# Performance work log

Measured on AMD Instinct MI355X. Metric: run time of the kernel, lower is better.

Reference implementation:

```python
"""Two layers of a hybrid decoder trunk with parallel head groups (Hymba-style).

Each layer applies two sandwich-normalised, adaLN-modulated sub-layers:
  1. token mixing: one combined input projection whose columns are split into
     (a) sliding-window GQA with learned per-head attention sinks and partial
         rotary (first quarter of each head dim), window 128, banded blocks;
     (b) a causal multi-scale pooling mixer (trailing means over 2/4/8/16
         positions minus the token, per-group linear map, per-channel scale);
     head-group outputs are concatenated and passed through one output projection.
  2. channel mixing: dense SwiGLU FFN.

Inputs:  x (BATCH, SEQ, D_MODEL) float32, c (BATCH, D_MODEL) float32,
         positions (BATCH, SEQ) int32, plus per-layer parameters stacked on a
         leading DEPTH axis.
Output:  (BATCH, SEQ, D_MODEL) residual stream after DEPTH layers.
"""
import jax, jax.numpy as jnp
from jax import lax
import numpy as np

D_MODEL = 1024
BATCH = 8
SEQ = 8192
DEPTH = 2

MIX_WIDTH = D_MODEL
ATTN_WIDTH = MIX_WIDTH // 2
POOL_WIDTH = MIX_WIDTH - ATTN_WIDTH
HEAD_DIM = 64
N_HEADS = ATTN_WIDTH // HEAD_DIM
N_KV_HEADS = 2
GROUP = N_HEADS // N_KV_HEADS
KV_WIDTH = N_KV_HEADS * HEAD_DIM
WINDOW = 128
BLOCK = 128
ROT_DIM = HEAD_DIM // 4
ROPE_THETA = 500000.0
POOL_WINDOWS = (2, 4, 8, 16)
N_POOL_GROUPS = len(POOL_WINDOWS)
POOL_GROUP_WIDTH = POOL_WIDTH // N_POOL_GROUPS
IN_WIDTH = ATTN_WIDTH + 2 * KV_WIDTH + POOL_WIDTH
D_FF = ((int(np.ceil(8 * D_MODEL / 3)) + 255) // 256) * 256
N_MOD = 6
EPS = 1e-6
NEG_INF = -1e30


def rms_norm(x, g):
    xf = x.astype(jnp.float32)
    y = xf * lax.rsqrt(jnp.mean(xf * xf, axis=-1, keepdims=True) + EPS)
    return (y * g.astype(jnp.float32)).astype(x.dtype)


def partial_rotary(t, positions):
    inv_freq = ROPE_THETA ** (-jnp.arange(0, ROT_DIM, 2, dtype=jnp.float32) / ROT_DIM)
    ang = positions.astype(jnp.float32)[:, :, None] * inv_freq
    cos = jnp.cos(ang)[:, :, None, :]
    sin = jnp.sin(ang)[:, :, None, :]
    tf = t.astype(jnp.float32)
    half = ROT_DIM // 2
    t1, t2, rest = tf[..., :half], tf[..., half:ROT_DIM], tf[..., ROT_DIM:]
    rot = jnp.concatenate([t1 * cos - t2 * sin, t2 * cos + t1 * sin, rest], axis=-1)
    return rot.astype(t.dtype)


def sliding_window_attention_with_sinks(q, k, v, sinks):
    B, S = q.shape[0], q.shape[1]
    nb = S // BLOCK
    qb = q.reshape(B, nb, BLOCK, N_KV_HEADS, GROUP, HEAD_DIM)
    kb = k.reshape(B, nb, BLOCK, N_KV_HEADS, HEAD_DIM)
    vb = v.reshape(B, nb, BLOCK, N_KV_HEADS, HEAD_DIM)
    pad = ((0, 0), (1, 0), (0, 0), (0, 0), (0, 0))
    k_cat = jnp.concatenate([jnp.pad(kb, pad)[:, :-1], kb], axis=2)
    v_cat = jnp.concatenate([jnp.pad(vb, pad)[:, :-1], vb], axis=2)
    scores = jnp.einsum("bnqkgd,bnskd->bnkgqs", qb, k_cat).astype(jnp.float32)
    scores = scores * (HEAD_DIM ** -0.5)
    qi = jnp.arange(BLOCK)[:, None]
    kj = jnp.arange(2 * BLOCK)[None, :]
    diff = qi + BLOCK - kj
    blk = jnp.arange(nb)[:, None, None]
    key_abs = blk * BLOCK + kj[None] - BLOCK
    valid = (diff[None] >= 0) & (diff[None] < WINDOW) & (key_abs >= 0)
    scores = jnp.where(valid[None, :, None, None], scores, NEG_INF)
    sink = jnp.broadcast_to(
        sinks.astype(jnp.float32).reshape(1, 1, N_KV_HEADS, GROUP, 1, 1),
        scores.shape[:-1] + (1,))
    probs = jax.nn.softmax(jnp.concatenate([scores, sink], axis=-1), axis=-1)[..., :-1]
    out = jnp.einsum("bnkgqs,bnskd->bnqkgd", probs.astype(v.dtype), v_cat)
    return out.reshape(B, S, N_HEADS * HEAD_DIM)


def causal_pool_mixer(u, pool_w, pool_scale):
    S = u.shape[1]
    t = jnp.arange(S, dtype=jnp.float32)[None, :, None]
    outs = []
    for gi, w in enumerate(POOL_WINDOWS):
        ug = u[..., gi * POOL_GROUP_WIDTH:(gi + 1) * POOL_GROUP_WIDTH].astype(jnp.float32)
        cs = jnp.pad(jnp.cumsum(ug, axis=1), ((0, 0), (1, 0), (0, 0)))
        upper = cs[:, 1:]
        lower = jnp.pad(cs, ((0, 0), (w - 1, 0), (0, 0)))[:, :S]
        count = jnp.minimum(t + 1.0, float(w))
        pooled = (upper - lower) / count - ug
        outs.append(jnp.einsum("bsc,cd->bsd", pooled.astype(u.dtype), pool_w[gi]))
    return jnp.concatenate(outs, axis=-1) * pool_scale


def setup_inputs(seed: int = 0) -> dict:
    key = jax.random.key(seed)
    ks = jax.random.split(key, 20)
    f32 = jnp.float32
    def nrm(k, shape, scale):
        return jax.random.normal(k, shape, f32) * scale
    x = jax.random.normal(ks[0], (BATCH, SEQ, D_MODEL), f32)
    c = jax.random.normal(ks[1], (BATCH, D_MODEL), f32)
    offsets = jax.random.randint(ks[2], (BATCH, 1), 0, 4096, dtype=jnp.int32)
    positions = (offsets + jnp.arange(SEQ, dtype=jnp.int32)[None, :]).astype(jnp.int32)
    return {
        "x": x,
        "c": c,
        "positions": positions,
        "ada_w": nrm(ks[3], (DEPTH, D_MODEL, N_MOD * D_MODEL), D_MODEL ** -0.5),
        "ada_b": nrm(ks[4], (DEPTH, N_MOD * D_MODEL), 0.02),
        "w_in": nrm(ks[5], (DEPTH, D_MODEL, IN_WIDTH), D_MODEL ** -0.5),
        "b_in": nrm(ks[6], (DEPTH, IN_WIDTH), 0.02),
        "sinks": nrm(ks[7], (DEPTH, N_HEADS), 1.0),
        "pool_w": nrm(ks[8], (DEPTH, N_POOL_GROUPS, POOL_GROUP_WIDTH, POOL_GROUP_WIDTH), POOL_GROUP_WIDTH ** -0.5),
        "pool_scale": 1.0 + nrm(ks[9], (DEPTH, POOL_WIDTH), 0.1),
        "w_out": nrm(ks[10], (DEPTH, MIX_WIDTH, D_MODEL), MIX_WIDTH ** -0.5),
        "w_gate": nrm(ks[11], (DEPTH, D_MODEL, D_FF), D_MODEL ** -0.5),
        "w_up": nrm(ks[12], (DEPTH, D_MODEL, D_FF), D_MODEL ** -0.5),
        "w_down": nrm(ks[13], (DEPTH, D_FF, D_MODEL), D_FF ** -0.5),
        "g_pre_mix": 1.0 + nrm(ks[14], (DEPTH, D_MODEL), 0.02),
        "g_post_mix": 1.0 + nrm(ks[15], (DEPTH, D_MODEL), 0.02),
        "g_pre_ffn": 1.0 + nrm(ks[16], (DEPTH, D_MODEL), 0.02),
        "g_post_ffn": 1.0 + nrm(ks[17], (DEPTH, D_MODEL), 0.02),
    }


def reference(x, c, positions, ada_w, ada_b, w_in, b_in, sinks, pool_w, pool_scale,
              w_out, w_gate, w_up, w_down, g_pre_mix, g_post_mix, g_pre_ffn, g_post_ffn):
    B, S = x.shape[0], x.shape[1]
    c_act = jax.nn.silu(c)
    for l in range(DEPTH):
        mod = c_act @ ada_w[l] + ada_b[l]
        shift_m, scale_m, gate_m, shift_f, scale_f, gate_f = [
            m[:, None, :] for m in jnp.split(mod, N_MOD, axis=-1)]

        h = rms_norm(x, g_pre_mix[l]) * (1.0 + scale_m) + shift_m
        proj = h @ w_in[l] + b_in[l]
        q, k, v, u = jnp.split(
            proj, [ATTN_WIDTH, ATTN_WIDTH + KV_WIDTH, ATTN_WIDTH + 2 * KV_WIDTH], axis=-1)
        q = partial_rotary(q.reshape(B, S, N_HEADS, HEAD_DIM), positions)
        k = partial_rotary(k.reshape(B, S, N_KV_HEADS, HEAD_DIM), positions)
        v = v.reshape(B, S, N_KV_HEADS, HEAD_DIM)
        attn_out = sliding_window_attention_with_sinks(q, k, v, sinks[l])
        pool_out = causal_pool_mixer(u, pool_w[l], pool_scale[l])
        mix = jnp.concatenate([attn_out, pool_out], axis=-1) @ w_out[l]
        x = x + gate_m * rms_norm(mix, g_post_mix[l])

        h = rms_norm(x, g_pre_ffn[l]) * (1.0 + scale_f) + shift_f
        f = (jax.nn.silu(h @ w_gate[l]) * (h @ w_up[l])) @ w_down[l]
        x = x + gate_f * rms_norm(f, g_post_ffn[l])
    return x
```

## Files before the change

kernel.hip:

```cpp
#include <hip/hip_runtime.h>
#include <hip/hip_cooperative_groups.h>
#include <cstdio>
#include <cstdint>
namespace cg = cooperative_groups;
#define LAS __attribute__((address_space(3)))
namespace pg8 {
#define PG8_LAS __attribute__((address_space(3)))
typedef unsigned short bf16_t;
typedef short bf16x8 __attribute__((ext_vector_type(8)));
typedef float f32x4 __attribute__((ext_vector_type(4)));
typedef unsigned u32x4 __attribute__((ext_vector_type(4)));
constexpr int BM = 256, BK = 64, HALF = 128, HTB = HALF * BK * 2  , STAGE_BYTES = 8 * HTB, NXCD = 8, WGM = 8;

__host__ __device__ __forceinline__ int lds_byte(int r, int c) { const int st = (r >> 4) * 2 + (c >> 5), rr = r & 15, cc = c & 31, ob = rr * 64 + cc * 2; return st * 1024 + (ob ^ (((ob >> 9) & 1) << 5)); }
__host__ __device__ __forceinline__ void stage_rc(int b, int& R, int& C) { const int st = b / 1024, sb = b % 1024, swz = sb ^ (((sb >> 9) & 1) << 5); R = (st >> 1) * 16 + swz / 64; C = (st & 1) * 32 + (swz % 64) / 2; }
__host__ __device__ __forceinline__ int perm32(int rho) { const int n = rho >> 4, i = rho & 15; return 8 * (i >> 2) + 4 * n + (i & 3); }

struct Unit { int pm, pn; };
struct Gemm { const bf16_t* A; const bf16_t* Bt; int M, N, K; };

struct StaticOrder {
    int nM, nN, nwg, G, c, rev;
    __host__ __device__ void init(int M, int N, int G_, int c_, int rev_ = 0) { nM = M / BM; nN = N / BM; nwg = nM * nN; G = G_; c = c_; rev = rev_; }
    __host__ __device__ bool next(int i, Unit& u) const {
// ... 203 lines not shown
    nloc = mine > 0u ? mine : 1u; nx = cnt > 0u ? cnt : 1u;
}

__device__ __forceinline__ void xcd_barrier(const XcdBarrier& b) {
    asm volatile("s_waitcnt vmcnt(0)" ::: "memory");
    __syncthreads();
    if (threadIdx.x == 0) {
        unsigned* bar = b.bar;
        __builtin_amdgcn_s_waitcnt(0);
        unsigned nloc = b.st[0], nx = b.st[1];
        if (nloc == 0u) { xcd_barrier_complete(bar, b.x, nloc, nx); b.st[0] = nloc; b.st[1] = nx; }
        const unsigned old = xb_add(&bar[XB_XSUB(b.x)], 1u);
        const unsigned gen = old / nloc;
        if (old + 1u == (gen + 1u) * nloc) {
            __builtin_amdgcn_fence(__ATOMIC_RELEASE, "agent");
            asm volatile("s_waitcnt vmcnt(0)" ::: "memory");
            const unsigned og = xb_add(&bar[XB_TOP], 1u);
            const unsigned tg = og / nx;
            if (og + 1u == (tg + 1u) * nx) xb_add(&bar[XB_TOPGEN], 1u);
            else XB_SPIN(xb_ld(&bar[XB_TOPGEN]) == tg, bar);
            __builtin_amdgcn_fence(__ATOMIC_ACQUIRE, "agent");
            xb_add(&bar[XB_XGEN(b.x)], 1u);
            asm volatile("s_waitcnt vmcnt(0)" ::: "memory");
        } else {
            XB_SPIN(xb_ld(&bar[XB_XGEN(b.x)]) == gen, bar);
            __builtin_amdgcn_fence(__ATOMIC_ACQUIRE, "agent");
            asm volatile("s_waitcnt vmcnt(0)" ::: "memory");
        }
    }
    __syncthreads();
}

constexpr int NB = 8, SEQ = 8192, DM = 1024, DEPTH = 2;
constexpr int T = NB * SEQ;
constexpr int INW = 1280, DFF = 2816, NMODW = 6 * DM;
constexpr int KCH = 32;
constexpr float EPS = 1e-6f;
constexpr float LOG2E = 1.4426950408889634f;

#define LAS __attribute__((address_space(3)))
typedef unsigned short bf16;
typedef unsigned v4u __attribute__((ext_vector_type(4)));
typedef unsigned v2u __attribute__((ext_vector_type(2)));
typedef float f32x4 __attribute__((ext_vector_type(4)));
typedef short bf16x8 __attribute__((ext_vector_type(8)));

constexpr size_t MiB = 1u << 20;
constexpr size_t WS_MODP = 640 * MiB;
constexpr size_t WS_MODF = 8 * MiB;
constexpr size_t WS_CS = 9 * MiB;
constexpr size_t WS_W = 16 * MiB, W_LAYER = 24 * MiB;
constexpr size_t W_IN = 0, W_OUT = 3 * MiB, W_GU = 5 * MiB, W_DN = 16 * MiB, W_PW = 22 * MiB;
constexpr size_t WS_H = 64 * MiB;
constexpr size_t WS_MIX = WS_H;
constexpr size_t WS_PROJ = 320 * MiB;
constexpr size_t WS_CONCAT = 480 * MiB;
constexpr size_t WS_ACT = 320 * MiB;
constexpr size_t WS_XA = 672 * MiB;
constexpr size_t WS_XB = 800 * MiB;
constexpr size_t WS_END = 928 * MiB;

constexpr int RING_BYTES = 131072;
constexpr int LDS_BYTES = 147456;

struct Args {
    const float* x; const float* c; const int* pos; const float* ada_w; const float* ada_b; const float* w_in; const float* b_in;
    const float* sinks; const float* pool_w; const float* pool_scale; const float* w_out; const float* w_gate; const float* w_up;
    const float* w_down; const float* g_pre_mix; const float* g_post_mix; const float* g_pre_ffn; const float* g_post_ffn;
    float* out; unsigned char* ws;
};

__device__ __constant__ double c_inv_freq[8] = {1.0, 0.19392274474868576, 0.03760603093086393, 0.007292664737217109,
                                                0.001414213562373095, 0.0002742481756762073, 5.318295896944988e-05, 1.031338537721246e-05};

__device__ __forceinline__ unsigned pk2(float lo, float hi) { return pg8::cvt_pk_bf16(lo, hi); }
__device__ __forceinline__ float bf_lo(unsigned w) { return __uint_as_float(w << 16); }
__device__ __forceinline__ float bf_hi(unsigned w) { return __uint_as_float(w & 0xffff0000u); }
__device__ __forceinline__ float wave_sum(float v) {
#pragma unroll
    for (int o = 1; o < 64; o <<= 1) v += __shfl_xor(v, o);
    return v;
}

namespace pg8 {
struct EpiInProj {
    static constexpr bool PERM = true, AFTER_DRAIN = false;
    bf16_t* O; const float* bias; const float* cs;
    __device__ __forceinline__ void operator()(const f32x4 (&acc)[2][2][4][2], const Unit& u, int wr, int wc, int fr, int fq) const {
        const int row0 = u.pm * BM + wr * 64 + fr; const int colt = u.pn * BM; const int col0 = colt + wc * 32 + 8 * fq;
        f32x4 bv[2][2];
#pragma unroll
        for (int bj = 0; bj < 2; ++bj)
#pragma unroll
            for (int n = 0; n < 2; ++n) bv[bj][n] = *(const f32x4*)(bias + col0 + bj * HALF + 4 * n);
        const bool rot_wave = (colt < 640) && ((wc & 1) == 0);
#pragma unroll
        for (int ai = 0; ai < 2; ++ai)
#pragma unroll
        for (int mh = 0; mh < 2; ++mh) {
            f32x4 cc[2][4];
#pragma unroll
            for (int mm = 0; mm < 2; ++mm)
#pragma unroll
                for (int q = 0; q < 4; ++q) cc[mm][q] = (f32x4){1.f, 1.f, 1.f, 1.f};
            if (rot_wave && fq < 2) {
#pragma unroll
                for (int mm = 0; mm < 2; ++mm) { const float* cr = cs + (size_t)(row0 + ai * HALF + (2 * mh + mm) * 16) * 16;
// ... 73 lines not shown
    const int c = lane & 7;
#pragma unroll
    for (int j = 0; j < 4; ++j) { const int n = (lane >> 3) + 8 * j; const LAS float* s = scr + (8 * c) * 33 + n;
        v4u o; o.x = pk2(s[0 * 33], s[1 * 33]); o.y = pk2(s[2 * 33], s[3 * 33]); o.z = pk2(s[4 * 33], s[5 * 33]); o.w = pk2(s[6 * 33], s[7 * 33]);
        *(v4u*)(WT + (size_t)(drow0 + n) * K + k0 + 8 * c) = o; }
    asm volatile("s_waitcnt lgkmcnt(0)" ::: "memory");
}

__device__ __forceinline__ void prologue(const Args& a, LAS unsigned char* lds) {
    int tid_ = threadIdx.x; asm volatile("" : "+v"(tid_)); const int tid = tid_, lane = tid & 63, wave = tid >> 6;
    unsigned char* ws = a.ws;
    __syncthreads();
    {
        LAS float* sc = (LAS float*)lds;
        for (int i = tid; i < NB * DM; i += 512) { const float v = a.c[i]; sc[i] = v / (1.0f + __expf(-v)); }
        __syncthreads();
        float* modp = (float*)(ws + WS_MODP);
        for (int item = blockIdx.x; item < DEPTH * KCH * 12; item += gridDim.x) {
            const int l = item / (KCH * 12), r = item % (KCH * 12), kc = r / 12, cb = r % 12, n = cb * 512 + tid;
            constexpr int KPI = DM / KCH;
            const float* w = a.ada_w + ((size_t)l * DM + kc * KPI) * NMODW + n;
            float acc[8];
#pragma unroll
            for (int b = 0; b < 8; ++b) acc[b] = 0.f;
#pragma unroll 1
            for (int kh = 0; kh < KPI; kh += 16) {
                float wv[16];
#pragma unroll
                for (int k = 0; k < 16; ++k) wv[k] = __builtin_nontemporal_load(w + (size_t)(kh + k) * NMODW);
#pragma unroll
                for (int k = 0; k < 16; ++k) {
                    const LAS float* sp = sc + kc * KPI + kh + k;
#pragma unroll
                    for (int b = 0; b < 8; ++b) acc[b] += sp[b * DM] * wv[k];
                    if ((k & 3) == 3) asm volatile("" ::: "memory");
                }
            }
#pragma unroll
            for (int b = 0; b < 8; ++b) modp[((size_t)(l * KCH + kc) * 8 + b) * NMODW + n] = acc[b];
        }
        __syncthreads();
    }
    {
        float* cs = (float*)(ws + WS_CS);
        for (int idx = blockIdx.x * 512 + tid; idx < T * 8; idx += gridDim.x * 512) {
            const int row = idx >> 3, j = idx & 7;
            const double rev = (double)a.pos[row] * c_inv_freq[j] * 0.15915494309189535;
            const float fr = (float)(rev - floor(rev));
            cs[(size_t)row * 16 + j] = __builtin_amdgcn_cosf(fr);
            cs[(size_t)row * 16 + 8 + j] = __builtin_amdgcn_sinf(fr);
        }
    }
    {
        LAS float* scr = (LAS float*)(lds + wave * 16384);
        const int gw = blockIdx.x * 8 + wave, ngw = gridDim.x * 8;
        constexpr int I_IN = 16 * 40, I_OUT = 16 * 32, I_G = 16 * 88, I_D = 44 * 32, I_P = 4 * 8;
        constexpr int PER_L = I_IN + I_OUT + 2 * I_G + I_D + I_P;
        for (int it = gw; it < DEPTH * PER_L; it += ngw) {
            const int l = it / PER_L; int r = it % PER_L;
            unsigned char* wl = ws + WS_W + (size_t)l * W_LAYER;
            if (r < I_IN) { const int kb = r / 40, nb = r % 40; transpose_item(a.w_in + (size_t)l * DM * INW, DM, INW, (bf16*)(wl + W_IN), 32 * nb, scr, 64 * kb, 32 * nb, lane); continue; } r -= I_IN;
            if (r < I_OUT) { const int kb = r / 32, nb = r % 32; transpose_item(a.w_out + (size_t)l * DM * DM, DM, DM, (bf16*)(wl + W_OUT), 32 * nb, scr, 64 * kb, 32 * nb, lane); continue; } r -= I_OUT;
            if (r < 2 * I_G) { const int up = r >= I_G; if (up) r -= I_G; const int kb = r / 88, nb = r % 88, n0 = 32 * nb;
                transpose_item((up ? a.w_up : a.w_gate) + (size_t)l * DM * DFF, DM, DFF, (bf16*)(wl + W_GU), 256 * (n0 >> 7) + (n0 & 127) + (up ? 128 : 0), scr, 64 * kb, n0, lane, up ? -0.6931471805599453f : -1.4426950408889634f); continue; } r -= 2 * I_G;
            if (r < I_D) { const int kb = r / 32, nb = r % 32; transpose_item(a.w_down + (size_t)l * DFF * DM, DFF, DM, (bf16*)(wl + W_DN), 32 * nb, scr, 64 * kb, 32 * nb, lane); continue; } r -= I_D;
            { const int gi = r / 8, q = r % 8, kb = q / 4, nb = q % 4;
              transpose_item(a.pool_w + ((size_t)l * 4 + gi) * 128 * 128, 128, 128, (bf16*)(wl + W_PW) + (size_t)gi * 128 * 128, 32 * nb, scr, 64 * kb, 32 * nb, lane); }
        }
    }
}

__device__ __forceinline__ float mod_val(const Args& a, int l, int b, int idx, int col) {
    const float* modp = (const float*)(a.ws + WS_MODP);
    const int n = idx * DM + col;
    float s = a.ada_b[l * NMODW + n];
#pragma unroll
    for (int kc = 0; kc < KCH; ++kc) s += modp[((size_t)(l * KCH + kc) * 8 + b) * NMODW + n];
    return s;
}
__device__ __forceinline__ float mod_fin(const Args& a, int l, int b, int idx, int col) {
    return ((const float*)(a.ws + WS_MODF))[((size_t)(l * 8 + b)) * NMODW + idx * DM + col];
}
__device__ __forceinline__ void mod_finalize(const Args& a) {
    float* modf = (float*)(a.ws + WS_MODF);
    for (int i = blockIdx.x * 512 + threadIdx.x; i < DEPTH * 8 * NMODW; i += gridDim.x * 512) {
        const int l = i / (8 * NMODW), r = i % (8 * NMODW), b = r / NMODW, n = r % NMODW;
        modf[i] = mod_val(a, l, b, n / DM, n % DM);
    }
}
__device__ __forceinline__ void unpack8(const v4u w, float (&f)[8]) {
#pragma unroll
    for (int e = 0; e < 4; ++e) { f[2 * e] = bf_lo(w[e]); f[2 * e + 1] = bf_hi(w[e]); }
}
__device__ __forceinline__ v4u pack8(const float (&f)[8]) { return (v4u){pk2(f[0], f[1]), pk2(f[2], f[3]), pk2(f[4], f[5]), pk2(f[6], f[7])}; }
__device__ __forceinline__ void rowwise_phase(const Args& a, LAS unsigned char* lds, bool from_partials, bool has_y, bool has_h, bool xin_bf, int xout_mode,
        const void* xin, const bf16* y, float* xout, bf16* xoutb, bf16* hout,
        int l_y, int gate_idx, const float* g_post, int l_h, int shift_idx, int scale_idx, const float* g_pre) {
    int tid_ = threadIdx.x; asm volatile("" : "+v"(tid_)); const int tid = tid_, lane = tid & 63, wave = tid >> 6;
    LAS float* vec = (LAS float*)lds;
    for (int tile = blockIdx.x; tile < T / 256; tile += gridDim.x) {
        const int b = tile / (SEQ / 256);
        __syncthreads();
        for (int col = tid; col < DM; col += 512) {
            if (from_partials) {
                if (has_y) vec[col] = mod_val(a, l_y, b, gate_idx, col) * g_post[col];
                if (has_h) { vec[DM + col] = g_pre[col] * (1.0f + mod_val(a, l_h, b, scale_idx, col)); vec[2 * DM + col] = mod_val(a, l_h, b, shift_idx, col); }
            } else {
                if (has_y) vec[col] = mod_fin(a, l_y, b, gate_idx, col) * g_post[col];
                if (has_h) { vec[DM + col] = g_pre[col] * (1.0f + mod_fin(a, l_h, b, scale_idx, col)); vec[2 * DM + col] = mod_fin(a, l_h, b, shift_idx, col); }
            }
        }
        __syncthreads();
#pragma unroll 1
        for (int r = wave * 4; r < 256; r += 32) {
            float v[4][2][8]; v4u yv[4][2];
#pragma unroll
            for (int h = 0; h < 4; ++h)
#pragma unroll
                for (int j = 0; j < 2; ++j) { const size_t off = ((size_t)tile * 256 + r + h) * DM + 8 * lane + 512 * j;
                    if (xin_bf) unpack8(__builtin_nontemporal_load((const v4u*)((const bf16*)xin + off)), v[h][j]);
// ... 18 lines not shown
                        for (int e = 0; e < 8; ++e) v[h][j][e] += gp[e] * (yf[e] * rstd[h]); } }
            }
            if (xout_mode == 1) {
#pragma unroll
                for (int h = 0; h < 4; ++h)
#pragma unroll
                    for (int j = 0; j < 2; ++j) { float* o = xout + ((size_t)tile * 256 + r + h) * DM + 8 * lane + 512 * j;
                        __builtin_nontemporal_store((f32x4){v[h][j][0], v[h][j][1], v[h][j][2], v[h][j][3]}, (f32x4*)o); __builtin_nontemporal_store((f32x4){v[h][j][4], v[h][j][5], v[h][j][6], v[h][j][7]}, (f32x4*)(o + 4)); }
            } else if (xout_mode == 2) {
#pragma unroll
                for (int h = 0; h < 4; ++h)
#pragma unroll
                    for (int j = 0; j < 2; ++j) { const v4u w = pack8(v[h][j]);
                        __builtin_nontemporal_store(w, (v4u*)(xoutb + ((size_t)tile * 256 + r + h) * DM + 8 * lane + 512 * j));
                        unpack8(w, v[h][j]); }
            }
            if (has_h) {
                float rstd[4];
#pragma unroll
                for (int h = 0; h < 4; ++h) { float ss = 0.f;
#pragma unroll
                    for (int j = 0; j < 2; ++j)
#pragma unroll
                        for (int e = 0; e < 8; ++e) ss += v[h][j][e] * v[h][j][e];
                    rstd[h] = __builtin_amdgcn_rsqf(wave_sum(ss) * (1.0f / DM) + EPS); }
#pragma unroll
                for (int j = 0; j < 2; ++j) { const LAS float* gsp = vec + DM + 8 * lane + 512 * j; const LAS float* shp = vec + 2 * DM + 8 * lane + 512 * j;
                    const f32x4 a0 = *(const LAS f32x4*)gsp, a1 = *(const LAS f32x4*)(gsp + 4), b0 = *(const LAS f32x4*)shp, b1 = *(const LAS f32x4*)(shp + 4);
                    const float gs[8] = {a0.x, a0.y, a0.z, a0.w, a1.x, a1.y, a1.z, a1.w}, sh[8] = {b0.x, b0.y, b0.z, b0.w, b1.x, b1.y, b1.z, b1.w};
#pragma unroll
                    for (int h = 0; h < 4; ++h) { float hv[8];
#pragma unroll
                        for (int e = 0; e < 8; ++e) hv[e] = v[h][j][e] * rstd[h] * gs[e] + sh[e];
                        *(v4u*)(hout + ((size_t)tile * 256 + r + h) * DM + 8 * lane + 512 * j) = pack8(hv); } }
            }
        }
    }
}

typedef short v4i16a_t __attribute__((ext_vector_type(4)));
__device__ __forceinline__ v2u lds_tr_a(const LAS bf16* p) { return __builtin_bit_cast(v2u, __builtin_amdgcn_ds_read_tr16_b64_v4i16((LAS v4i16a_t*)p)); }
__device__ __forceinline__ void attn_phase(LAS unsigned char* lds, const bf16* PROJ, bf16* CONCAT, const float* sinks) {
    int tid_ = threadIdx.x; asm volatile("" : "+v"(tid_)); const int tid = tid_, lane = tid & 63, wave = tid >> 6, fr = lane & 15, fq = lane >> 4;
    LAS bf16* Ks = (LAS bf16*)lds;
    LAS bf16* Vs = (LAS bf16*)(lds + 36864);
    v4u kv[4], vv[4];
#define ATT_LOAD_KV(uu) do { const int kh_ = (uu) & 1, n_ = ((uu) >> 1) & 63, b_ = (uu) >> 7; const long rb_ = (long)b_ * SEQ + n_ * 128 - 128; \
        _Pragma("unroll") for (int i = 0; i < 4; ++i) { const int kj = lane + 64 * i; kv[i] = (v4u){0u, 0u, 0u, 0u}; vv[i] = (v4u){0u, 0u, 0u, 0u}; \
            if (n_ > 0 || kj >= 128) { const bf16* p = PROJ + (size_t)(rb_ + kj) * INW + kh_ * 64 + wave * 8; kv[i] = *(const v4u*)(p + 512); vv[i] = *(const v4u*)(p + 640); } } } while (0)
    bf16x8 qf[4][2];
#define ATT_LOAD_Q(uu) do { const int kh_ = (uu) & 1, n_ = ((uu) >> 1) & 63, b_ = (uu) >> 7; const size_t qr_ = (size_t)b_ * SEQ + n_ * 128 + (wave & 1) * 64 + fr; \
        _Pragma("unroll") for (int i = 0; i < 4; ++i) { const bf16* qp = PROJ + (qr_ + 16 * i) * INW + (kh_ * 4 + (wave >> 1)) * 64 + 8 * fq; \
            qf[i][0] = __builtin_nontemporal_load((const bf16x8*)qp); qf[i][1] = __builtin_nontemporal_load((const bf16x8*)(qp + 32)); } } while (0)
    if ((int)blockIdx.x < NB * 64 * 2) { ATT_LOAD_KV((int)blockIdx.x); ATT_LOAD_Q((int)blockIdx.x); }
    for (int u = blockIdx.x; u < NB * 64 * 2; u += gridDim.x) {
        const int kh = u & 1, n = (u >> 1) & 63, b = u >> 7;
        const int g = wave >> 1, h = kh * 4 + g;
        const size_t qrow0 = (size_t)b * SEQ + n * 128 + (wave & 1) * 64 + fr;
#pragma unroll
        for (int i = 0; i < 4; ++i) { const int kj = lane + 64 * i;
            *(LAS v4u*)(Ks + kj * 72 + wave * 8) = kv[i];
            *(LAS v4u*)(Vs + kj * 72 + wave * 8) = vv[i]; }
        __syncthreads();
        if (u + (int)gridDim.x < NB * 64 * 2) ATT_LOAD_KV(u + (int)gridDim.x);
        const float sink = sinks[h];
        const int firstblk = (n == 0);
#pragma unroll
        for (int p = 0; p < 2; ++p) {
            const int q16a = (wave & 1) * 4 + 2 * p, kt0 = q16a;
            f32x4 st[2][10];
            bf16x8 kfr[10][2];
            const LAS bf16* kp0 = Ks + (16 * kt0 + fr) * 72 + 8 * fq;
#define ATT_LDK(t) do { kfr[t][0] = *(const LAS bf16x8*)(kp0 + (t) * 16 * 72); kfr[t][1] = *(const LAS bf16x8*)(kp0 + (t) * 16 * 72 + 32); } while (0)
            ATT_LDK(0);
#pragma unroll
            for (int t = 0; t < 10; ++t) {
                if (t + 1 < 10) ATT_LDK(t + 1);
#pragma unroll
                for (int x = 0; x < 2; ++x) {
                    if (x + 8 - t == 9 || x + 8 - t == -1) { st[x][t] = (f32x4){-1e30f, -1e30f, -1e30f, -1e30f}; continue; }
                    f32x4 acc = (f32x4){0.f, 0.f, 0.f, 0.f};
                    acc = __builtin_amdgcn_mfma_f32_16x16x32_bf16(kfr[t][0], qf[2 * p + x][0], acc, 0, 0, 0);
                    acc = __builtin_amdgcn_mfma_f32_16x16x32_bf16(kfr[t][1], qf[2 * p + x][1], acc, 0, 0, 0);
                    st[x][t] = acc;
                }
            }
#undef ATT_LDK
            float inv[2];
#pragma unroll
            for (int x = 0; x < 2; ++x) {
                float mx = -1e30f;
#pragma unroll
                for (int t = 0; t < 10; ++t) {
                    const int D = x + 8 - t;
                    if (D == 9 || D == -1) continue;
                    const bool tile_off = firstblk && (kt0 + t < 8);
#pragma unroll
                    for (int r = 0; r < 4; ++r) { const int dl = fr - 4 * fq - r;
                        bool valid = !tile_off;
                        if (D == 8) valid = valid && (dl < 0);
                        if (D == 0) valid = valid && (dl >= 0);
                        const float sv = valid ? st[x][t][r] : -1e30f; st[x][t][r] = sv; mx = fmaxf(mx, sv); }
                }
                mx = fmaxf(mx, __shfl_xor(mx, 16)); mx = fmaxf(mx, __shfl_xor(mx, 32)); mx = fmaxf(mx, sink);
                const float mb = mx * LOG2E;
                float lsum = 0.f;
#pragma unroll
                for (int t = 0; t < 10; ++t) {
                    const int D = x + 8 - t;
                    if (D == 9 || D == -1) { st[x][t] = (f32x4){0.f, 0.f, 0.f, 0.f}; continue; }
#pragma unroll
                    for (int r = 0; r < 4; ++r) { const float pe = __builtin_amdgcn_exp2f(st[x][t][r] * LOG2E - mb); st[x][t][r] = pe; lsum += pe; }
                }
                lsum += __shfl_xor(lsum, 16); lsum += __shfl_xor(lsum, 32); lsum += __builtin_amdgcn_exp2f(sink * LOG2E - mb);
                inv[x] = 1.0f / lsum;
            }
            f32x4 ot[2][4];
#pragma unroll
            for (int x = 0; x < 2; ++x)
#pragma unroll
                for (int dt = 0; dt < 4; ++dt) ot[x][dt] = (f32x4){0.f, 0.f, 0.f, 0.f};
            const LAS bf16* vp0 = Vs + (16 * kt0 + 4 * fq + (fr >> 2)) * 72 + 4 * (fr & 3);
            v2u vlo[5][4], vhi[5][4];
#define ATT_LDV(s) do { _Pragma("unroll") for (int dt = 0; dt < 4; ++dt) { vlo[s][dt] = lds_tr_a(vp0 + (s) * 32 * 72 + 16 * dt); vhi[s][dt] = lds_tr_a(vp0 + (s) * 32 * 72 + 16 * 72 + 16 * dt); } } while (0)
#pragma unroll
            for (int s2 = 0; s2 < 5; ++s2) {
                ATT_LDV(s2);
                bf16x8 pf[2];
#pragma unroll
                for (int x = 0; x < 2; ++x) { v4u pw; pw.x = pk2(st[x][2 * s2][0], st[x][2 * s2][1]); pw.y = pk2(st[x][2 * s2][2], st[x][2 * s2][3]);
                    pw.z = pk2(st[x][2 * s2 + 1][0], st[x][2 * s2 + 1][1]); pw.w = pk2(st[x][2 * s2 + 1][2], st[x][2 * s2 + 1][3]); pf[x] = __builtin_bit_cast(bf16x8, pw); }
#pragma unroll
                for (int dt = 0; dt < 4; ++dt) {
                    const bf16x8 vf = __builtin_bit_cast(bf16x8, (v4u){vlo[s2][dt].x, vlo[s2][dt].y, vhi[s2][dt].x, vhi[s2][dt].y});
#pragma unroll
                    for (int x = 0; x < 2; ++x) ot[x][dt] = __builtin_amdgcn_mfma_f32_16x16x32_bf16(vf, pf[x], ot[x][dt], 0, 0, 0);
                }
            }
#undef ATT_LDV
#pragma unroll
            for (int x = 0; x < 2; ++x) {
                LAS bf16* stg = (LAS bf16*)(lds + 73728) + (wave * 2 + x) * (16 * 72);
#pragma unroll
                for (int dt = 0; dt < 4; ++dt) *(LAS v2u*)(stg + fr * 72 + 16 * dt + 4 * fq) = (v2u){pk2(ot[x][dt][0] * inv[x], ot[x][dt][1] * inv[x]), pk2(ot[x][dt][2] * inv[x], ot[x][dt][3] * inv[x])};
                bf16* op = CONCAT + (qrow0 - fr + 16 * (2 * p + x)) * DM + h * 64;
#pragma unroll
                for (int i = 0; i < 2; ++i) { const int row = 8 * i + (lane >> 3), chn = lane & 7;
                    *(v4u*)(op + (size_t)row * DM + chn * 8) = *(const LAS v4u*)(stg + row * 72 + chn * 8); }
            }
        }
        if (u + (int)gridDim.x < NB * 64 * 2) ATT_LOAD_Q(u + (int)gridDim.x);
        __syncthreads();
    }
#undef ATT_LOAD_KV
#undef ATT_LOAD_Q
}

constexpr int PL_US = 136;
template <int W> __device__ __forceinline__ void pool_load(const bf16* PROJ, int gi, int tt, int lane, v4u (&raw)[8]) {
    const size_t t0 = (size_t)tt * 16; const int s0 = (int)(t0 & (SEQ - 1));
    const int ch = lane & 15, rs = lane >> 4;
#pragma unroll
    for (int i = 0; i < 8; ++i) { const int r = rs + 4 * i;
        raw[i] = (v4u){0u, 0u, 0u, 0u};
        if (4 * i + 3 >= 17 - W) { if (s0 - 16 + r >= 0) raw[i] = *(const v4u*)(PROJ + (t0 - 16 + r) * INW + 768 + gi * 128 + ch * 8); } }
}
typedef short v4i16_t __attribute__((ext_vector_type(4)));
__device__ __forceinline__ v2u lds_tr(const LAS bf16* p) { return __builtin_bit_cast(v2u, __builtin_amdgcn_ds_read_tr16_b64_v4i16((LAS v4i16_t*)p)); }
template <int W> __device__ __forceinline__ void pool_compute(bf16* CONCAT, const LAS bf16* wl, LAS bf16* ust, const float* pscale, int gi, int tt, int lane, const v4u (&raw)[8]) {
    const int fr = lane & 15, fq = lane >> 4;
    const size_t t0 = (size_t)tt * 16; const int s0 = (int)(t0 & (SEQ - 1));
    {
        const int ch = lane & 15, rs = lane >> 4;
#pragma unroll
        for (int i = 0; i < 8; ++i) { const int r = rs + 4 * i; if (4 * i + 3 >= 17 - W) *(LAS v4u*)(ust + r * PL_US + ch * 8) = raw[i]; }
    }
    const int s = s0 + fr;
    const int cnt = (s + 1 < W) ? (s + 1) : W;
    const float invc = 1.0f / (float)cnt;
    bf16x8 band;
    { float bv[8];
#pragma unroll
      for (int j = 0; j < 8; ++j) { const int rel = 8 * fq + j - 16 - fr;
          bv[j] = ((rel > -W && rel <= 0) ? 1.0f : 0.0f) - ((rel == 0) ? (float)cnt : 0.0f); }
      band = __builtin_bit_cast(bf16x8, (v4u){pk2(bv[0], bv[1]), pk2(bv[2], bv[3]), pk2(bv[4], bv[5]), pk2(bv[6], bv[7])}); }
    f32x4 pl[8];
    const LAS bf16* trp = ust + (8 * fq + ((lane & 15) >> 2)) * PL_US + 4 * (lane & 3);
#pragma unroll
    for (int a = 0; a < 8; ++a) {
        const v2u lo = lds_tr(trp + 16 * a), hi = lds_tr(trp + 4 * PL_US + 16 * a);
        const bf16x8 ua = __builtin_bit_cast(bf16x8, (v4u){lo.x, lo.y, hi.x, hi.y});
        pl[a] = __builtin_amdgcn_mfma_f32_16x16x32_bf16(ua, band, (f32x4){0.f, 0.f, 0.f, 0.f}, 0, 0, 0);
    }
    bf16x8 pf[4];
#pragma unroll
    for (int ks = 0; ks < 4; ++ks)
        pf[ks] = __builtin_bit_cast(bf16x8, (v4u){pk2(pl[2 * ks][0] * invc, pl[2 * ks][1] * invc), pk2(pl[2 * ks][2] * invc, pl[2 * ks][3] * invc),
                                                  pk2(pl[2 * ks + 1][0] * invc, pl[2 * ks + 1][1] * invc), pk2(pl[2 * ks + 1][2] * invc, pl[2 * ks + 1][3] * invc)});
#pragma unroll
    for (int nt = 0; nt < 8; ++nt) {
        f32x4 acc = (f32x4){0.f, 0.f, 0.f, 0.f};
        const LAS bf16* wp = wl + (16 * nt + fr) * PL_US + 4 * fq;
#pragma unroll
        for (int ks = 0; ks < 4; ++ks) { const v2u lo = *(const LAS v2u*)(wp + 32 * ks), hi = *(const LAS v2u*)(wp + 32 * ks + 16);
            acc = __builtin_amdgcn_mfma_f32_16x16x32_bf16(__builtin_bit_cast(bf16x8, (v4u){lo.x, lo.y, hi.x, hi.y}), pf[ks], acc, 0, 0, 0); }
        const int d = gi * 128 + 16 * nt + 4 * fq;
        const f32x4 sc = *(const f32x4*)(pscale + d);
        *(LAS v2u*)(ust + fr * PL_US + 16 * nt + 4 * fq) = (v2u){pk2(acc[0] * sc.x, acc[1] * sc.y), pk2(acc[2] * sc.z, acc[3] * sc.w)};
    }
#pragma unroll
    for (int i = 0; i < 4; ++i) { const int row = 4 * i + (lane >> 4), chn = lane & 15;
        const v4u w = *(const LAS v4u*)(ust + row * PL_US + chn * 8);
        *(v4u*)(CONCAT + (t0 + row) * DM + 512 + gi * 128 + chn * 8) = w; }
}
template <int W> __device__ __forceinline__ void pool_group(const bf16* PROJ, bf16* CONCAT, const LAS bf16* wl, LAS bf16* ust, const float* pscale, int gi, int gw, int ngw, int lane) {
    v4u ra[8], rb[8];
    {
        const int ch = lane & 15, rs = lane >> 4;
#pragma unroll
        for (int i = 0; i < 8; ++i) if (!(4 * i + 3 >= 17 - W)) *(LAS v4u*)(ust + (rs + 4 * i) * PL_US + ch * 8) = (v4u){0u, 0u, 0u, 0u};
    }
    int tt = gw;
    if (tt < T / 16) pool_load<W>(PROJ, gi, tt, lane, ra);
    while (tt < T / 16) {
        const int tn = tt + ngw;
        if (tn < T / 16) pool_load<W>(PROJ, gi, tn, lane, rb);
        pool_compute<W>(CONCAT, wl, ust, pscale, gi, tt, lane, ra);
        tt = tn;
        if (tt >= T / 16) break;
        const int tn2 = tt + ngw;
        if (tn2 < T / 16) pool_load<W>(PROJ, gi, tn2, lane, ra);
        pool_compute<W>(CONCAT, wl, ust, pscale, gi, tt, lane, rb);
        tt = tn2;
    }
}
__device__ __forceinline__ void pool_phase(LAS unsigned char* lds, const bf16* PROJ, bf16* CONCAT, const bf16* PWT, const float* pscale) {
    int tid_ = threadIdx.x; asm volatile("" : "+v"(tid_)); const int tid = tid_, lane = tid & 63, wave = tid >> 6;
    LAS bf16* wl = (LAS bf16*)lds;
    LAS bf16* ust = (LAS bf16*)(lds + 36864 + wave * 8704);
    const bool quad = (gridDim.x & 3) == 0;
    const int gw = quad ? (int)(blockIdx.x >> 2) * 8 + wave : (int)blockIdx.x * 8 + wave, ngw = quad ? (int)(gridDim.x >> 2) * 8 : (int)gridDim.x * 8;
#pragma unroll 1
    for (int g = 0; g < (quad ? 1 : 4); ++g) {
        const int gi = quad ? (int)(blockIdx.x & 3) : g;
        __syncthreads();
        { const int row = tid >> 2, q = tid & 3; const bf16* src = PWT + ((size_t)gi * 128 + row) * 128 + q * 32;
#pragma unroll
          for (int e = 0; e < 4; ++e) *(LAS v4u*)(wl + row * PL_US + q * 32 + e * 8) = *(const v4u*)(src + e * 8); }
        __syncthreads();
        if (gi == 0) pool_group<2>(PROJ, CONCAT, wl, ust, pscale, gi, gw, ngw, lane);
        else if (gi == 1) pool_group<4>(PROJ, CONCAT, wl, ust, pscale, gi, gw, ngw, lane);
        else if (gi == 2) pool_group<8>(PROJ, CONCAT, wl, ust, pscale, gi, gw, ngw, lane);
        else pool_group<16>(PROJ, CONCAT, wl, ust, pscale, gi, gw, ngw, lane);
    }
    __syncthreads();
}

#ifndef REP_P
#define REP_P 1
#endif
#ifndef REP_G
#define REP_G 1
#endif
#ifndef REP_R
#define REP_R 1
#endif
#ifndef REP_G
#define REP_G 1
#endif
#ifndef REP_IN
#define REP_IN REP_G
#endif
#ifndef REP_GU
#define REP_GU REP_G
#endif
#ifndef REP_DN
#define REP_DN REP_G
#endif
#ifndef REP_PL
#define REP_PL 1
#endif
#ifndef REP_A
#define REP_A 1
#endif
__global__ void __launch_bounds__(512, 2) fwd_kernel(Args a) {
    extern __shared__ __attribute__((aligned(16))) unsigned char lds_raw[];
    cg::grid_group grid = cg::this_grid();
    LAS unsigned char* lds = (LAS unsigned char*)lds_raw;
    unsigned char* ws = a.ws;
    bf16* H = (bf16*)(ws + WS_H); bf16* MIX = (bf16*)(ws + WS_MIX); bf16* PROJ = (bf16*)(ws + WS_PROJ);
    bf16* CONCAT = (bf16*)(ws + WS_CONCAT); bf16* ACT = (bf16*)(ws + WS_ACT);
    const float* cs = (const float*)(ws + WS_CS); bf16* XA = (bf16*)(ws + WS_XA); bf16* XB = (bf16*)(ws + WS_XB);
    volatile LAS unsigned* MISC = (volatile LAS unsigned*)(lds + RING_BYTES + 64);
    if (threadIdx.x == 0) { MISC[0] = 0u; MISC[1] = 0u; }
    __syncthreads();
    XcdBarrier bar = xcd_barrier_post((unsigned*)ws, MISC);
#ifndef REP_S
#define REP_S 1
#endif
#define SEAM() do { for (int rs_ = 0; rs_ < REP_S; ++rs_) xcd_barrier(bar); } while (0)

    for (int rep = 0; rep < REP_P; ++rep) prologue(a, lds);
    if (a.ws == nullptr) grid.sync();
    SEAM();
    for (int rep = 0; rep < REP_R; ++rep) rowwise_phase(a, lds, true, false, true, false, 2, a.x, nullptr, nullptr, XB, H, 0, 0, nullptr, 0, 0, 1, a.g_pre_mix);
    mod_finalize(a);
    SEAM();
#pragma unroll 1
    for (int l = 0; l < DEPTH; ++l) {
        unsigned char* wl = ws + WS_W + (size_t)l * W_LAYER;
        for (int rep = 0; rep < REP_IN; ++rep) {
            pg8::Gemm g{H, (const bf16*)(wl + W_IN), T, INW, DM}; pg8::StaticOrder S; S.init(T, INW, gridDim.x, blockIdx.x);
            pg8::EpiInProj E{PROJ, a.b_in + l * INW, cs};
            pg8::gemm_phase<pg8::EpiInProj, pg8::StaticOrder, true, true>(lds, g, S, E);
        }
        SEAM();
        for (int rep = 0; rep < REP_A; ++rep) attn_phase(lds, PROJ, CONCAT, a.sinks + l * 8);
        for (int rep = 0; rep < REP_PL; ++rep) pool_phase(lds, PROJ, CONCAT, (const bf16*)(wl + W_PW), a.pool_scale + l * 512);
        SEAM();
        for (int rep = 0; rep < REP_G; ++rep) {
            pg8::Gemm g{CONCAT, (const bf16*)(wl + W_OUT), T, DM, DM}; pg8::StaticOrder S; S.init(T, DM, gridDim.x, blockIdx.x);
            pg8::EpiBf16<0> E{MIX, DM, nullptr, 0, 0, 1.f};
            pg8::gemm_phase<pg8::EpiBf16<0>, pg8::StaticOrder, true, true>(lds, g, S, E);
        }
        SEAM();
        for (int rep = 0; rep < REP_R; ++rep) rowwise_phase(a, lds, false, true, true, true, 2, XB, MIX, nullptr, XA, H, l, 2, a.g_post_mix + l * DM, l, 3, 4, a.g_pre_ffn + l * DM);
        SEAM();
#if defined(PROBE_HOT)
#pragma unroll 1
        for (int rep = 0; rep < 2; ++rep) {
            pg8::Gemm g{H, (const bf16*)(wl + W_GU), T, 2 * DFF, rep == 0 ? PROBE_HOT_K : DM}; pg8::DualOrder S; S.so.init(T, 2 * DFF, gridDim.x, blockIdx.x); S.c = blockIdx.x; S.rounds = 22; S.hot = (rep == 0);
            pg8::EpiSwiGLU E{rep == 0 ? MIX : ACT};
            pg8::gemm_phase<pg8::EpiSwiGLU, pg8::DualOrder, true, true>(lds, g, S, E);
            if (rep == 0) SEAM();
        }
#else
#if defined(FFN_SPLIT)
#pragma unroll 1
        for (int hf = 0; hf < 2; ++hf) {
            const size_t r0 = (size_t)hf * (T / 2);
            {
                pg8::Gemm g{H + r0 * DM, (const bf16*)(wl + W_GU), T / 2, 2 * DFF, DM}; pg8::StaticOrder S; S.init(T / 2, 2 * DFF, gridDim.x, blockIdx.x);
                pg8::EpiSwiGLU E{ACT + r0 * DFF};
                pg8::gemm_phase<pg8::EpiSwiGLU, pg8::StaticOrder, true, true>(lds, g, S, E);
            }
            SEAM();
            {
                pg8::Gemm g{ACT + r0 * DFF, (const bf16*)(wl + W_DN), T / 2, DM, DFF}; pg8::StaticOrder S; S.init(T / 2, DM, gridDim.x, blockIdx.x, 1);
                pg8::EpiBf16<0> E{MIX + r0 * DM, DM, nullptr, 0, 0, 1.f};
                pg8::gemm_phase<pg8::EpiBf16<0>, pg8::StaticOrder, true, true>(lds, g, S, E);
            }
            SEAM();
        }
#else
        for (int rep = 0; rep < REP_GU; ++rep) {
            pg8::Gemm g{H, (const bf16*)(wl + W_GU), T, 2 * DFF, DM}; pg8::StaticOrder S; S.init(T, 2 * DFF, gridDim.x, blockIdx.x);
            pg8::EpiSwiGLU E{ACT};
            pg8::gemm_phase<pg8::EpiSwiGLU, pg8::StaticOrder, true, true>(lds, g, S, E);
        }
        SEAM();
        for (int rep = 0; rep < REP_DN; ++rep) {
            pg8::Gemm g{ACT, (const bf16*)(wl + W_DN), T, DM, DFF}; pg8::StaticOrder S; S.init(T, DM, gridDim.x, blockIdx.x, 1);
            pg8::EpiBf16<0> E{MIX, DM, nullptr, 0, 0, 1.f};
            pg8::gemm_phase<pg8::EpiBf16<0>, pg8::StaticOrder, true, true>(lds, g, S, E);
        }
        SEAM();
#endif
#endif
        const bool more = (l + 1 < DEPTH);
        for (int rep = 0; rep < REP_R; ++rep) rowwise_phase(a, lds, false, true, more, true, more ? 2 : 1, XA, MIX, a.out, XB, H, l, 5, a.g_post_ffn + l * DM, l + 1, 0, 1, a.g_pre_mix + (more ? (l + 1) * DM : 0));
        if (more) SEAM();
// ... 28 lines not shown
```

Baseline: 3.203 ms.

## Fold pool group linear map and scale into output projection weights

The per-group pooling linear map and per-channel scale are algebraically folded into the pool half of the output projection weights during the prologue. The pool phase then writes the normalised pooled means directly, dropping the second MFMA matmul and the LDS weight staging. The attention phase also gains an XCD-aware unit remapping when the grid is 256 blocks, to improve cache locality. This moves a small weight-only matmul into the prologue and changes bf16 rounding order, and the MIX buffer is moved to a separate workspace offset.

```diff
diff --git a/kernel.hip b/kernel.hip
--- a/kernel.hip
+++ b/kernel.hip
@@ -279,7 +279,7 @@
 constexpr size_t WS_W = 16 * MiB, W_LAYER = 24 * MiB;
 constexpr size_t W_IN = 0, W_OUT = 3 * MiB, W_GU = 5 * MiB, W_DN = 16 * MiB, W_PW = 22 * MiB;
 constexpr size_t WS_H = 64 * MiB;
-constexpr size_t WS_MIX = WS_H;
+constexpr size_t WS_MIX = 192 * MiB;
 constexpr size_t WS_PROJ = 320 * MiB;
 constexpr size_t WS_CONCAT = 480 * MiB;
 constexpr size_t WS_ACT = 320 * MiB;
@@ -459,10 +459,33 @@
         }
     }
     {
+        for (int item = blockIdx.x; item < DEPTH * 128; item += gridDim.x) {
+            const int l = item >> 7, r = item & 127, gi = r >> 5, c0 = ((r >> 1) & 15) * 8, n = (r & 1) * 512 + tid;
+            const float* wo = a.w_out + (size_t)l * DM * DM + (size_t)(512 + gi * 128) * DM + n;
+            const float* pw = a.pool_w + ((size_t)(l * 4 + gi) * 128 + c0) * 128;
+            const float* ps = a.pool_scale + l * 512 + gi * 128;
+            float acc[8];
+#pragma unroll
+            for (int c = 0; c < 8; ++c) acc[c] = 0.f;
+#pragma unroll 1
+            for (int d0 = 0; d0 < 128; d0 += 16) {
+                float wv[16];
+#pragma unroll
+                for (int d = 0; d < 16; ++d) wv[d] = wo[(size_t)(d0 + d) * DM] * ps[d0 + d];
+#pragma unroll
+                for (int d = 0; d < 16; ++d)
+#pragma unroll
+                    for (int c = 0; c < 8; ++c) acc[c] += pw[c * 128 + d0 + d] * wv[d];
+            }
+            bf16* dst = (bf16*)(ws + WS_W + (size_t)l * W_LAYER + W_OUT) + (size_t)n * DM + 512 + gi * 128 + c0;
+            *(v4u*)dst = (v4u){pk2(acc[0], acc[1]), pk2(acc[2], acc[3]), pk2(acc[4], acc[5]), pk2(acc[6], acc[7])};
+        }
+    }
+    {
         LAS float* scr = (LAS float*)(lds + wave * 16384);
         const int gw = blockIdx.x * 8 + wave, ngw = gridDim.x * 8;
-        constexpr int I_IN = 16 * 40, I_OUT = 16 * 32, I_G = 16 * 88, I_D = 44 * 32, I_P = 4 * 8;
-        constexpr int PER_L = I_IN + I_OUT + 2 * I_G + I_D + I_P;
+        constexpr int I_IN = 16 * 40, I_OUT = 8 * 32  , I_G = 16 * 88, I_D = 44 * 32;
+        constexpr int PER_L = I_IN + I_OUT + 2 * I_G + I_D;
         for (int it = gw; it < DEPTH * PER_L; it += ngw) {
             const int l = it / PER_L; int r = it % PER_L;
             unsigned char* wl = ws + WS_W + (size_t)l * W_LAYER;
@@ -470,9 +493,7 @@
             if (r < I_OUT) { const int kb = r / 32, nb = r % 32; transpose_item(a.w_out + (size_t)l * DM * DM, DM, DM, (bf16*)(wl + W_OUT), 32 * nb, scr, 64 * kb, 32 * nb, lane); continue; } r -= I_OUT;
             if (r < 2 * I_G) { const int up = r >= I_G; if (up) r -= I_G; const int kb = r / 88, nb = r % 88, n0 = 32 * nb;
                 transpose_item((up ? a.w_up : a.w_gate) + (size_t)l * DM * DFF, DM, DFF, (bf16*)(wl + W_GU), 256 * (n0 >> 7) + (n0 & 127) + (up ? 128 : 0), scr, 64 * kb, n0, lane, up ? -0.6931471805599453f : -1.4426950408889634f); continue; } r -= 2 * I_G;
-            if (r < I_D) { const int kb = r / 32, nb = r % 32; transpose_item(a.w_down + (size_t)l * DFF * DM, DFF, DM, (bf16*)(wl + W_DN), 32 * nb, scr, 64 * kb, 32 * nb, lane); continue; } r -= I_D;
-            { const int gi = r / 8, q = r % 8, kb = q / 4, nb = q % 4;
-              transpose_item(a.pool_w + ((size_t)l * 4 + gi) * 128 * 128, 128, 128, (bf16*)(wl + W_PW) + (size_t)gi * 128 * 128, 32 * nb, scr, 64 * kb, 32 * nb, lane); }
+            if (r < I_D) { const int kb = r / 32, nb = r % 32; transpose_item(a.w_down + (size_t)l * DFF * DM, DFF, DM, (bf16*)(wl + W_DN), 32 * nb, scr, 64 * kb, 32 * nb, lane); }
         }
     }
 }
@@ -597,8 +618,11 @@
 #define ATT_LOAD_Q(uu) do { const int kh_ = (uu) & 1, n_ = ((uu) >> 1) & 63, b_ = (uu) >> 7; const size_t qr_ = (size_t)b_ * SEQ + n_ * 128 + (wave & 1) * 64 + fr; \
         _Pragma("unroll") for (int i = 0; i < 4; ++i) { const bf16* qp = PROJ + (qr_ + 16 * i) * INW + (kh_ * 4 + (wave >> 1)) * 64 + 8 * fq; \
             qf[i][0] = __builtin_nontemporal_load((const bf16x8*)qp); qf[i][1] = __builtin_nontemporal_load((const bf16x8*)(qp + 32)); } } while (0)
-    if ((int)blockIdx.x < NB * 64 * 2) { ATT_LOAD_KV((int)blockIdx.x); ATT_LOAD_Q((int)blockIdx.x); }
-    for (int u = blockIdx.x; u < NB * 64 * 2; u += gridDim.x) {
+    const bool xmap = (gridDim.x == 256);
+#define ATT_UNIT(lin) (xmap ? ((((lin) >> 8) * 2 + (((lin) & 7) >> 2)) * 128 + (32 * ((lin) & 1) + (((lin) & 255) >> 3)) * 2 + ((((lin) & 7) >> 1) & 1)) : (lin))
+    if ((int)blockIdx.x < NB * 64 * 2) { ATT_LOAD_KV(ATT_UNIT((int)blockIdx.x)); ATT_LOAD_Q(ATT_UNIT((int)blockIdx.x)); }
+    for (int ul = blockIdx.x; ul < NB * 64 * 2; ul += gridDim.x) {
+        const int u = ATT_UNIT(ul);
         const int kh = u & 1, n = (u >> 1) & 63, b = u >> 7;
         const int g = wave >> 1, h = kh * 4 + g;
         const size_t qrow0 = (size_t)b * SEQ + n * 128 + (wave & 1) * 64 + fr;
@@ -607,7 +631,7 @@
             *(LAS v4u*)(Ks + kj * 72 + wave * 8) = kv[i];
             *(LAS v4u*)(Vs + kj * 72 + wave * 8) = vv[i]; }
         __syncthreads();
-        if (u + (int)gridDim.x < NB * 64 * 2) ATT_LOAD_KV(u + (int)gridDim.x);
+        if (ul + (int)gridDim.x < NB * 64 * 2) ATT_LOAD_KV(ATT_UNIT(ul + (int)gridDim.x));
         const float sink = sinks[h];
         const int firstblk = (n == 0);
 #pragma unroll
@@ -694,11 +718,12 @@
                     *(v4u*)(op + (size_t)row * DM + chn * 8) = *(const LAS v4u*)(stg + row * 72 + chn * 8); }
             }
         }
-        if (u + (int)gridDim.x < NB * 64 * 2) ATT_LOAD_Q(u + (int)gridDim.x);
+        if (ul + (int)gridDim.x < NB * 64 * 2) ATT_LOAD_Q(ATT_UNIT(ul + (int)gridDim.x));
         __syncthreads();
     }
 #undef ATT_LOAD_KV
 #undef ATT_LOAD_Q
+#undef ATT_UNIT
 }
 
 constexpr int PL_US = 136;
@@ -712,7 +737,7 @@
 }
 typedef short v4i16_t __attribute__((ext_vector_type(4)));
 __device__ __forceinline__ v2u lds_tr(const LAS bf16* p) { return __builtin_bit_cast(v2u, __builtin_amdgcn_ds_read_tr16_b64_v4i16((LAS v4i16_t*)p)); }
-template <int W> __device__ __forceinline__ void pool_compute(bf16* CONCAT, const LAS bf16* wl, LAS bf16* ust, const float* pscale, int gi, int tt, int lane, const v4u (&raw)[8]) {
+template <int W> __device__ __forceinline__ void pool_compute(bf16* CONCAT, LAS bf16* ust, int gi, int tt, int lane, const v4u (&raw)[8]) {
     const int fr = lane & 15, fq = lane >> 4;
     const size_t t0 = (size_t)tt * 16; const int s0 = (int)(t0 & (SEQ - 1));
     {
@@ -737,28 +762,14 @@
         const bf16x8 ua = __builtin_bit_cast(bf16x8, (v4u){lo.x, lo.y, hi.x, hi.y});
         pl[a] = __builtin_amdgcn_mfma_f32_16x16x32_bf16(ua, band, (f32x4){0.f, 0.f, 0.f, 0.f}, 0, 0, 0);
     }
-    bf16x8 pf[4];
-#pragma unroll
-    for (int ks = 0; ks < 4; ++ks)
-        pf[ks] = __builtin_bit_cast(bf16x8, (v4u){pk2(pl[2 * ks][0] * invc, pl[2 * ks][1] * invc), pk2(pl[2 * ks][2] * invc, pl[2 * ks][3] * invc),
-                                                  pk2(pl[2 * ks + 1][0] * invc, pl[2 * ks + 1][1] * invc), pk2(pl[2 * ks + 1][2] * invc, pl[2 * ks + 1][3] * invc)});
-#pragma unroll
-    for (int nt = 0; nt < 8; ++nt) {
-        f32x4 acc = (f32x4){0.f, 0.f, 0.f, 0.f};
-        const LAS bf16* wp = wl + (16 * nt + fr) * PL_US + 4 * fq;
-#pragma unroll
-        for (int ks = 0; ks < 4; ++ks) { const v2u lo = *(const LAS v2u*)(wp + 32 * ks), hi = *(const LAS v2u*)(wp + 32 * ks + 16);
-            acc = __builtin_amdgcn_mfma_f32_16x16x32_bf16(__builtin_bit_cast(bf16x8, (v4u){lo.x, lo.y, hi.x, hi.y}), pf[ks], acc, 0, 0, 0); }
-        const int d = gi * 128 + 16 * nt + 4 * fq;
-        const f32x4 sc = *(const f32x4*)(pscale + d);
-        *(LAS v2u*)(ust + fr * PL_US + 16 * nt + 4 * fq) = (v2u){pk2(acc[0] * sc.x, acc[1] * sc.y), pk2(acc[2] * sc.z, acc[3] * sc.w)};
-    }
+#pragma unroll
+    for (int a = 0; a < 8; ++a) *(LAS v2u*)(ust + fr * PL_US + 16 * a + 4 * fq) = (v2u){pk2(pl[a][0] * invc, pl[a][1] * invc), pk2(pl[a][2] * invc, pl[a][3] * invc)};
 #pragma unroll
     for (int i = 0; i < 4; ++i) { const int row = 4 * i + (lane >> 4), chn = lane & 15;
         const v4u w = *(const LAS v4u*)(ust + row * PL_US + chn * 8);
         *(v4u*)(CONCAT + (t0 + row) * DM + 512 + gi * 128 + chn * 8) = w; }
 }
-template <int W> __device__ __forceinline__ void pool_group(const bf16* PROJ, bf16* CONCAT, const LAS bf16* wl, LAS bf16* ust, const float* pscale, int gi, int gw, int ngw, int lane) {
+template <int W> __device__ __forceinline__ void pool_group(const bf16* PROJ, bf16* CONCAT, LAS bf16* ust, int gi, int gw, int ngw, int lane) {
     v4u ra[8], rb[8];
     {
         const int ch = lane & 15, rs = lane >> 4;
@@ -770,33 +781,26 @@
     while (tt < T / 16) {
         const int tn = tt + ngw;
         if (tn < T / 16) pool_load<W>(PROJ, gi, tn, lane, rb);
-        pool_compute<W>(CONCAT, wl, ust, pscale, gi, tt, lane, ra);
+        pool_compute<W>(CONCAT, ust, gi, tt, lane, ra);
         tt = tn;
         if (tt >= T / 16) break;
         const int tn2 = tt + ngw;
         if (tn2 < T / 16) pool_load<W>(PROJ, gi, tn2, lane, ra);
-        pool_compute<W>(CONCAT, wl, ust, pscale, gi, tt, lane, rb);
+        pool_compute<W>(CONCAT, ust, gi, tt, lane, rb);
         tt = tn2;
     }
 }
-__device__ __forceinline__ void pool_phase(LAS unsigned char* lds, const bf16* PROJ, bf16* CONCAT, const bf16* PWT, const float* pscale) {
+__device__ __forceinline__ void pool_phase(LAS unsigned char* lds, const bf16* PROJ, bf16* CONCAT) {
     int tid_ = threadIdx.x; asm volatile("" : "+v"(tid_)); const int tid = tid_, lane = tid & 63, wave = tid >> 6;
-    LAS bf16* wl = (LAS bf16*)lds;
-    LAS bf16* ust = (LAS bf16*)(lds + 36864 + wave * 8704);
-    const bool quad = (gridDim.x & 3) == 0;
-    const int gw = quad ? (int)(blockIdx.x >> 2) * 8 + wave : (int)blockIdx.x * 8 + wave, ngw = quad ? (int)(gridDim.x >> 2) * 8 : (int)gridDim.x * 8;
+    LAS bf16* ust = (LAS bf16*)(lds + wave * 8704);
+    __syncthreads();
 #pragma unroll 1
-    for (int g = 0; g < (quad ? 1 : 4); ++g) {
-        const int gi = quad ? (int)(blockIdx.x & 3) : g;
-        __syncthreads();
-        { const int row = tid >> 2, q = tid & 3; const bf16* src = PWT + ((size_t)gi * 128 + row) * 128 + q * 32;
-#pragma unroll
-          for (int e = 0; e < 4; ++e) *(LAS v4u*)(wl + row * PL_US + q * 32 + e * 8) = *(const v4u*)(src + e * 8); }
-        __syncthreads();
-        if (gi == 0) pool_group<2>(PROJ, CONCAT, wl, ust, pscale, gi, gw, ngw, lane);
-        else if (gi == 1) pool_group<4>(PROJ, CONCAT, wl, ust, pscale, gi, gw, ngw, lane);
-        else if (gi == 2) pool_group<8>(PROJ, CONCAT, wl, ust, pscale, gi, gw, ngw, lane);
-        else pool_group<16>(PROJ, CONCAT, wl, ust, pscale, gi, gw, ngw, lane);
+    for (int gi = 0; gi < 4; ++gi) {
+        const int gw = blockIdx.x * 8 + wave, ngw = gridDim.x * 8;
+        if (gi == 0) pool_group<2>(PROJ, CONCAT, ust, gi, gw, ngw, lane);
+        else if (gi == 1) pool_group<4>(PROJ, CONCAT, ust, gi, gw, ngw, lane);
+        else if (gi == 2) pool_group<8>(PROJ, CONCAT, ust, gi, gw, ngw, lane);
+        else pool_group<16>(PROJ, CONCAT, ust, gi, gw, ngw, lane);
     }
     __syncthreads();
 }
@@ -861,7 +865,7 @@
         }
         SEAM();
         for (int rep = 0; rep < REP_A; ++rep) attn_phase(lds, PROJ, CONCAT, a.sinks + l * 8);
-        for (int rep = 0; rep < REP_PL; ++rep) pool_phase(lds, PROJ, CONCAT, (const bf16*)(wl + W_PW), a.pool_scale + l * 512);
+        for (int rep = 0; rep < REP_PL; ++rep) pool_phase(lds, PROJ, CONCAT);
         SEAM();
         for (int rep = 0; rep < REP_G; ++rep) {
             pg8::Gemm g{CONCAT, (const bf16*)(wl + W_OUT), T, DM, DM}; pg8::StaticOrder S; S.init(T, DM, gridDim.x, blockIdx.x);
```

Measured after the change: 3.163 ms, median of 2. No clear change (-1.2%).
